# Optimization experiments

Hardware: AMD Instinct MI355X
Metric: run time of the kernel (lower is better)

Reference implementation:

```python
"""One layer of a hybrid bidirectional encoder trunk applied to two request groups that share the same weights.

Layer (post-norm, DeepNorm residual scaling alpha = (2*DEPTH)^(1/4)):
  x <- LN1(alpha*x + 0.5*SwiGLU_1(x))                 (macaron half-step FFN)
  x <- LN2(alpha*x + Mixer(x))                         (parallel gated token mixers)
  x <- LN3(alpha*x + 0.5*SwiGLU_2(x))                 (macaron half-step FFN)
Mixer: one combined input projection whose columns are partitioned into
  windowed GQA (16 q heads, 4 kv heads, head_dim 64, +/-128 window, per-head sink logit, partial rotary)
  bidirectional HGRN2 (8 heads, state 128x128, forward/backward forget gates and lower bounds)
  two per-channel sigmoid merge gates;
each branch is projected to D_MODEL, merged by the gates, then one output projection.
Inputs: x_prompt (BATCH, SEQ, D_MODEL), x_sample (DEC_BATCH, DEC_SEQ, D_MODEL).
Outputs: (y_prompt (BATCH, SEQ, D_MODEL), y_sample (DEC_BATCH, DEC_SEQ, D_MODEL)).
"""
import jax, jax.numpy as jnp
from jax import lax
import numpy as np

D_MODEL = 1024
BATCH = 16
SEQ = 4096
DEPTH = 1
DEC_BATCH = 1
DEC_SEQ = 16384

ATT_HEADS = 16
ATT_KV_HEADS = 4
ATT_HEAD_DIM = 64
ATT_GROUP = ATT_HEADS // ATT_KV_HEADS
WINDOW = 128
ATT_BLOCK = 128
ROT_DIM = ATT_HEAD_DIM // 4
ROPE_THETA = 500000.0
NEG_BIG = -1e30
HG_HEADS = 8
HG_DK = 128
HG_DV = 128
HG_CHUNK = 64
D_FF = 2816
LN_EPS = 1e-5
RMS_EPS = 1e-6
DN_ALPHA = (2.0 * DEPTH) ** 0.25
DN_BETA = (8.0 * DEPTH) ** -0.25
COL_WIDTHS = (ATT_HEADS * ATT_HEAD_DIM, ATT_KV_HEADS * ATT_HEAD_DIM, ATT_KV_HEADS * ATT_HEAD_DIM,
              HG_HEADS * HG_DK, HG_HEADS * HG_DK, HG_HEADS * HG_DK,
              HG_HEADS * HG_DV, HG_HEADS * HG_DV, D_MODEL, D_MODEL)
SPLIT_POINTS = tuple(int(s) for s in np.cumsum(COL_WIDTHS)[:-1])
D_IN_PROJ = int(sum(COL_WIDTHS))


def _layer_norm(x, g, b):
    xf = x.astype(jnp.float32)
    mu = jnp.mean(xf, axis=-1, keepdims=True)
    var = jnp.mean(jnp.square(xf - mu), axis=-1, keepdims=True)
    return ((xf - mu) * lax.rsqrt(var + LN_EPS)).astype(x.dtype) * g + b


def _swiglu(x, w_in, w_out):
    gate, up = jnp.split(x @ w_in, 2, axis=-1)
    return (jax.nn.silu(gate) * up) @ w_out


def _rope_partial(x, pos):
    half = ROT_DIM // 2
    inv = ROPE_THETA ** (-jnp.arange(half, dtype=jnp.float32) / half)
    ang = pos.astype(jnp.float32)[:, None] * inv[None, :]
    cos = jnp.cos(ang)[None, :, None, :].astype(x.dtype)
    sin = jnp.sin(ang)[None, :, None, :].astype(x.dtype)
    x1 = x[..., :half]
    x2 = x[..., half:ROT_DIM]
    return jnp.concatenate([x1 * cos - x2 * sin, x2 * cos + x1 * sin, x[..., ROT_DIM:]], axis=-1)


def _window_attention(q, k, v, sink):
    B, L = q.shape[0], q.shape[1]
    nb = L // ATT_BLOCK
    qb = q.reshape(B, nb, ATT_BLOCK, ATT_KV_HEADS, ATT_GROUP, ATT_HEAD_DIM)
    pad = ((0, 0), (ATT_BLOCK, ATT_BLOCK), (0, 0), (0, 0))
    kb = jnp.pad(k, pad).reshape(B, nb + 2, ATT_BLOCK, ATT_KV_HEADS, ATT_HEAD_DIM)
    vb = jnp.pad(v, pad).reshape(B, nb + 2, ATT_BLOCK, ATT_KV_HEADS, ATT_HEAD_DIM)
    kw = jnp.concatenate([kb[:, :-2], kb[:, 1:-1], kb[:, 2:]], axis=2)
    vw = jnp.concatenate([vb[:, :-2], vb[:, 1:-1], vb[:, 2:]], axis=2)
    qi = jnp.arange(ATT_BLOCK)[:, None]
    kj = jnp.arange(3 * ATT_BLOCK)[None, :] - ATT_BLOCK
    band = jnp.abs(kj - qi) <= WINDOW
    sink_l = sink.astype(jnp.float32).reshape(ATT_KV_HEADS, ATT_GROUP)[None, :, :, None, None]
    scale = ATT_HEAD_DIM ** -0.5

    def one_block(args):
        qn, kn, vn, n = args
        kpos = n * ATT_BLOCK + kj
        valid = band & (kpos >= 0) & (kpos < L)
        s = jnp.einsum('bqkgd,bskd->bkgqs', qn, kn).astype(jnp.float32) * scale
        s = jnp.where(valid, s, NEG_BIG)
        m = jnp.maximum(jnp.max(s, axis=-1, keepdims=True), sink_l)
        e = jnp.exp(s - m)
        p = e / (jnp.sum(e, axis=-1, keepdims=True) + jnp.exp(sink_l - m))
        return jnp.einsum('bkgqs,bskd->bqkgd', p.astype(vn.dtype), vn)

    out = lax.map(one_block, (jnp.swapaxes(qb, 0, 1), jnp.swapaxes(kw, 0, 1),
                              jnp.swapaxes(vw, 0, 1), jnp.arange(nb)))
    return jnp.swapaxes(out, 0, 1).reshape(B, L, ATT_HEADS * ATT_HEAD_DIM)


def _hgrn2_chunk_scan(q, k, v, logf):
    B, H, L, dk = q.shape
    dv = v.shape[-1]
    nc = L // HG_CHUNK
    q = q.reshape(B, H, nc, HG_CHUNK, dk)
    k = k.reshape(B, H, nc, HG_CHUNK, dk)
    v = v.reshape(B, H, nc, HG_CHUNK, dv)
    b = jnp.cumsum(logf.reshape(B, H, nc, HG_CHUNK, dk), axis=3)
    b_last = b[:, :, :, -1:, :]
    q_dec = q * jnp.exp(b)
    k_inv = k * jnp.exp(-b)
    k_end = k * jnp.exp(b_last - b)
    incl = jnp.tril(jnp.ones((HG_CHUNK, HG_CHUNK), dtype=bool))
    a = jnp.where(incl, jnp.einsum('bhnid,bhnjd->bhnij', q_dec, k_inv), 0.0)
    o_intra = jnp.einsum('bhnij,bhnje->bhnie', a, v)
    s_chunk = jnp.einsum('bhncd,bhnce->bhnde', k_end, v)
    decay = jnp.exp(b_last[:, :, :, 0, :])

    def step(s, inp):
        dec, sc = inp
        return dec[..., None] * s + sc, s

    s0 = jnp.zeros((B, H, dk, dv), jnp.float32)
    _, s_prev = lax.scan(step, s0, (jnp.moveaxis(decay, 2, 0), jnp.moveaxis(s_chunk, 2, 0)))
    s_prev = jnp.moveaxis(s_prev, 0, 2)
    o_inter = jnp.einsum('bhncd,bhnde->bhnce', q_dec, s_prev)
    return (o_intra + o_inter).reshape(B, H, L, dv)


def _hgrn2_branch(hq, hf_fwd, hf_bwd, hi, hg, lb_fwd, lb_bwd, norm_g):
    B, L = hq.shape[0], hq.shape[1]

    def heads(t):
        return t.astype(jnp.float32).reshape(B, L, HG_HEADS, -1).transpose(0, 2, 1, 3)

    q = heads(jax.nn.silu(hq))
    v = heads(hi)

    def direction(fz, lb, reverse):
        f = heads(lb + (1.0 - lb) * jax.nn.sigmoid(fz.astype(jnp.float32)))
        qq, kk, vv, lf = q, 1.0 - f, v, jnp.log(f)
        if reverse:
            qq, kk, vv, lf = (jnp.flip(t, axis=2) for t in (qq, kk, vv, lf))
        o = _hgrn2_chunk_scan(qq, kk, vv, lf)
        return jnp.flip(o, axis=2) if reverse else o

    o = direction(hf_fwd, lb_fwd, False) + direction(hf_bwd, lb_bwd, True)
    o = o * lax.rsqrt(jnp.mean(o * o, axis=-1, keepdims=True) + RMS_EPS) * norm_g.astype(jnp.float32)
    o = o.transpose(0, 2, 1, 3).reshape(B, L, HG_HEADS * HG_DV)
    return (o * jax.nn.silu(hg.astype(jnp.float32))).astype(hq.dtype)


def _mixer(x, w_in, sink, lb_fwd, lb_bwd, norm_g, w_o_attn, w_o_hgrn, w_out):
    B, L, _ = x.shape
    aq, ak, av, hq, hff, hfb, hi, hg, ga, gh = jnp.split(x @ w_in, SPLIT_POINTS, axis=-1)
    pos = jnp.arange(L)
    aq = _rope_partial(aq.reshape(B, L, ATT_HEADS, ATT_HEAD_DIM), pos)
    ak = _rope_partial(ak.reshape(B, L, ATT_KV_HEADS, ATT_HEAD_DIM), pos)
    av = av.reshape(B, L, ATT_KV_HEADS, ATT_HEAD_DIM)
    attn = _window_attention(aq, ak, av, sink) @ w_o_attn
    hgrn = _hgrn2_branch(hq, hff, hfb, hi, hg, lb_fwd, lb_bwd, norm_g) @ w_o_hgrn
    merged = jax.nn.sigmoid(ga) * attn + jax.nn.sigmoid(gh) * hgrn
    return merged @ w_out


def setup_inputs(seed: int = 0) -> dict:
    key = jax.random.key(seed)
    ks = jax.random.split(key, 20)
    f32 = jnp.float32
    nrm = lambda k, shape, s: jax.random.normal(k, shape, f32) * s
    return {
        "x_prompt": nrm(ks[0], (BATCH, SEQ, D_MODEL), 1.0),
        "x_sample": nrm(ks[1], (DEC_BATCH, DEC_SEQ, D_MODEL), 1.0),
        "ffn1_w_in": nrm(ks[2], (DEPTH, D_MODEL, 2 * D_FF), D_MODEL ** -0.5),
        "ffn1_w_out": nrm(ks[3], (DEPTH, D_FF, D_MODEL), DN_BETA * D_FF ** -0.5),
        "ln1_g": 1.0 + nrm(ks[4], (DEPTH, D_MODEL), 0.05),
        "ln1_b": nrm(ks[5], (DEPTH, D_MODEL), 0.02),
        "w_in": nrm(ks[6], (DEPTH, D_MODEL, D_IN_PROJ), D_MODEL ** -0.5),
        "attn_sink": nrm(ks[7], (DEPTH, ATT_HEADS), 0.5),
        "hgrn_lb": 1.0 + nrm(ks[8], (2, DEPTH + 1, HG_HEADS * HG_DK), 0.1),
        "hgrn_norm_g": 1.0 + nrm(ks[9], (DEPTH, HG_DV), 0.05),
        "w_o_attn": nrm(ks[10], (DEPTH, ATT_HEADS * ATT_HEAD_DIM, D_MODEL), (ATT_HEADS * ATT_HEAD_DIM) ** -0.5),
        "w_o_hgrn": nrm(ks[11], (DEPTH, HG_HEADS * HG_DV, D_MODEL), (HG_HEADS * HG_DV) ** -0.5),
        "w_out": nrm(ks[12], (DEPTH, D_MODEL, D_MODEL), DN_BETA * D_MODEL ** -0.5),
        "ln2_g": 1.0 + nrm(ks[13], (DEPTH, D_MODEL), 0.05),
        "ln2_b": nrm(ks[14], (DEPTH, D_MODEL), 0.02),
        "ffn2_w_in": nrm(ks[15], (DEPTH, D_MODEL, 2 * D_FF), D_MODEL ** -0.5),
        "ffn2_w_out": nrm(ks[16], (DEPTH, D_FF, D_MODEL), DN_BETA * D_FF ** -0.5),
        "ln3_g": 1.0 + nrm(ks[17], (DEPTH, D_MODEL), 0.05),
        "ln3_b": nrm(ks[18], (DEPTH, D_MODEL), 0.02),
    }


def reference(x_prompt, x_sample, ffn1_w_in, ffn1_w_out, ln1_g, ln1_b, w_in, attn_sink, hgrn_lb,
              hgrn_norm_g, w_o_attn, w_o_hgrn, w_out, ln2_g, ln2_b, ffn2_w_in, ffn2_w_out, ln3_g, ln3_b):
    lb_sched = jnp.cumsum(jax.nn.softmax(hgrn_lb.astype(jnp.float32), axis=1), axis=1)

    def trunk(x):
        for l in range(DEPTH):
            lb_f = lb_sched[0, l].astype(x.dtype)
            lb_b = lb_sched[1, l].astype(x.dtype)
            x = _layer_norm(DN_ALPHA * x + 0.5 * _swiglu(x, ffn1_w_in[l], ffn1_w_out[l]), ln1_g[l], ln1_b[l])
            mix = _mixer(x, w_in[l], attn_sink[l], lb_f, lb_b, hgrn_norm_g[l], w_o_attn[l], w_o_hgrn[l], w_out[l])
            x = _layer_norm(DN_ALPHA * x + mix, ln2_g[l], ln2_b[l])
            x = _layer_norm(DN_ALPHA * x + 0.5 * _swiglu(x, ffn2_w_in[l], ffn2_w_out[l]), ln3_g[l], ln3_b[l])
        return x

    y_prompt = trunk(x_prompt)
    y_sample = trunk(x_sample)
    return (y_prompt, y_sample)
```

## Files before the change

### kernel.hip

```cpp
#include <hip/hip_runtime.h>
#include <hip/hip_cooperative_groups.h>
#include <cstdio>
#include <cstdint>
namespace cg = cooperative_groups;
namespace pg8 {
#define PG8_LAS __attribute__((address_space(3)))
typedef unsigned short bf16_t;
typedef short bf16x8 __attribute__((ext_vector_type(8)));
typedef float f32x4 __attribute__((ext_vector_type(4)));
typedef unsigned u32x4 __attribute__((ext_vector_type(4)));
constexpr int BM = 256, BK = 64, HALF = 128, HTB = HALF * BK * 2  , STAGE_BYTES = 8 * HTB, NXCD = 8, WGM = 8;

__host__ __device__ __forceinline__ int lds_byte(int r, int c) { const int st = (r >> 4) * 2 + (c >> 5), rr = r & 15, cc = c & 31, ob = rr * 64 + cc * 2; return st * 1024 + (ob ^ (((ob >> 9) & 1) << 5)); }
__host__ __device__ __forceinline__ void stage_rc(int b, int& R, int& C) { const int st = b / 1024, sb = b % 1024, swz = sb ^ (((sb >> 9) & 1) << 5); R = (st >> 1) * 16 + swz / 64; C = (st & 1) * 32 + (swz % 64) / 2; }
__host__ __device__ __forceinline__ int perm32(int rho) { const int n = rho >> 4, i = rho & 15; return 8 * (i >> 2) + 4 * n + (i & 3); }

struct Unit { int pm, pn; };
struct Gemm { const bf16_t* A; const bf16_t* Bt; int M, N, K; };

struct StaticOrder {
    int nM, nN, nwg, G, c;
    __host__ __device__ void init(int M, int N, int G_, int c_) { nM = M / BM; nN = N / BM; nwg = nM * nN; G = G_; c = c_; }
    __host__ __device__ bool next(int i, Unit& u) const {
        const long L = (long)i * G + c; if (L >= nwg) return false;
// ... 144 lines not shown
        cur = nxt; cA = nA; cB = nB; ++ui;
        if constexpr (ALIGN_EPI) { if (wr == 1) PG8_BAR; }
    }
    PG8_WAIT_V(0);
    if constexpr (!ALIGN_EPI) { if (wr == 0) PG8_BAR; }
    PG8_BAR;
    if constexpr (Epi::AFTER_DRAIN) { E.fused(acc, cur, wr, wc, fr, fq, lds, wid, lane); S.done(cur); }
#undef PG8_SA
#undef PG8_SB
#undef PG8_STAGE
#undef PG8_LDA
#undef PG8_LDB
#undef PG8_MMA
#undef PG8_WAIT_V
#undef PG8_WAIT_L
#undef PG8_BAR
#undef PG8_SCHED
}
}

#define LAS __attribute__((address_space(3)))
typedef unsigned short bf16_t;
typedef float f32x4 __attribute__((ext_vector_type(4)));
typedef short bf16x8 __attribute__((ext_vector_type(8)));
typedef unsigned u32x4 __attribute__((ext_vector_type(4)));
typedef unsigned u32x2 __attribute__((ext_vector_type(2)));

constexpr int NWAVES = 8, NTHR = 512;
constexpr int DM = 1024, DFF = 2816, DPROJ = 8704;
constexpr int M_PROMPT = 65536, M_ALL = 81920, GROWS = 16384, NGROUPS = 5;
constexpr int C_AQ = 0, C_AK = 1024, C_AV = 1280, C_HQ = 1536, C_HFF = 2560, C_HFB = 3584, C_HI = 4608, C_HG = 5632, C_GA = 6656, C_GH = 7680;
constexpr float LN_EPS = 1e-5f, RMS_EPS = 1e-6f;
constexpr float DN_ALPHA = 1.189207115002721f;

constexpr size_t MiB = 1u << 20;
constexpr size_t WS_W1IN = 0, WS_W1OUT = 11 * MiB, WS_WIN = 17 * MiB, WS_WOA = 34 * MiB, WS_WOH = 36 * MiB, WS_WOUT = 38 * MiB, WS_W2IN = 40 * MiB, WS_W2OUT = 51 * MiB;
constexpr size_t WS_BAR = 60 * MiB;
constexpr size_t WS_XB = 64 * MiB;
constexpr size_t WS_H = 224 * MiB;
constexpr size_t WS_PROJ = 224 * MiB;
constexpr size_t WS_ATTO = 496 * MiB;
constexpr size_t WS_HGG = 528 * MiB;
constexpr size_t WS_SLOC = 560 * MiB;
constexpr size_t WS_DLOG = 592 * MiB;
constexpr size_t WS_OF = 594 * MiB;
constexpr size_t WS_OB = 658 * MiB;
constexpr size_t WS_T1 = 722 * MiB;
constexpr size_t WS_MRG = 786 * MiB;
constexpr size_t WS_END = 818 * MiB;
constexpr int LDS_BYTES = 147456;

struct Params { const float* in[19]; float* out; unsigned char* ws; };

__device__ __forceinline__ unsigned f2bf(float f) { unsigned u = __builtin_bit_cast(unsigned, f); return (u + 0x7fffu + ((u >> 16) & 1u)) >> 16; }
__device__ __forceinline__ unsigned pk2(float lo, float hi) { return f2bf(lo) | (f2bf(hi) << 16); }
__device__ __forceinline__ float bf2f(unsigned h) { return __builtin_bit_cast(float, h << 16); }
__device__ __forceinline__ float bflo(unsigned w) { return __builtin_bit_cast(float, w << 16); }
__device__ __forceinline__ float bfhi(unsigned w) { return __builtin_bit_cast(float, w & 0xffff0000u); }
__device__ __forceinline__ float sigmoidf_(float x) { return __builtin_amdgcn_rcpf(1.0f + __expf(-x)); }
__device__ __forceinline__ float siluf_(float x) { return x * sigmoidf_(x); }
__device__ __forceinline__ float wave_sum(float v) {
#pragma unroll
    for (int o = 1; o < 64; o <<= 1) v += __shfl_xor(v, o);
    return v;
}

#define XB_TMO      128
#define XB_XCNT(j)  (256  + 64 * (j))
#define XB_XSUB(j)  (1280 + 64 * (j))
#define XB_XGEN(j)  (2304 + 64 * (j))
#define XB_TOP      3328
#define XB_TOPGEN   3392
#define XCD_BAR_WORDS 3456
#define XB_SPIN_CAP (1u << 18)

__device__ __forceinline__ unsigned xb_ld(unsigned* p)              { return __hip_atomic_load(p, __ATOMIC_RELAXED, __HIP_MEMORY_SCOPE_AGENT); }
__device__ __forceinline__ unsigned xb_add(unsigned* p, unsigned v) { return __hip_atomic_fetch_add(p, v, __ATOMIC_RELAXED, __HIP_MEMORY_SCOPE_AGENT); }
__device__ __forceinline__ unsigned xb_xcc_id() { return (unsigned)__builtin_amdgcn_s_getreg((3 << 11) | 20) & 0xFu; }
#define XB_SPIN(cond, bar) do { unsigned _sp = 0; while (cond) { __builtin_amdgcn_s_sleep(1); \
    if ((++_sp & 255u) == 0u) { if (xb_ld(&(bar)[XB_TMO])) break; if (_sp > XB_SPIN_CAP) { atomicAdd(&(bar)[XB_TMO], 1u); break; } } } } while (0)

struct XcdBarrier {
    unsigned* bar; unsigned x;
    volatile LAS unsigned* st;
};

__device__ __forceinline__ XcdBarrier xcd_barrier_post(unsigned* bar, volatile LAS unsigned* st) {
    XcdBarrier b; b.bar = bar; b.x = xb_xcc_id(); b.st = st;
    if (threadIdx.x == 0) (void)xb_add(&bar[XB_XCNT(b.x)], 1u);
    return b;
}
__device__ __forceinline__ void xcd_barrier_complete(unsigned* bar, unsigned x, unsigned& nloc, unsigned& nx) {
    const unsigned G = gridDim.x * gridDim.y * gridDim.z;
    unsigned sum, cnt, mine, sp = 0u;
    for (;;) {
        sum = 0u; cnt = 0u; mine = 0u;
#pragma unroll
        for (unsigned j = 0; j < 16; ++j) { const unsigned c = xb_ld(&bar[XB_XCNT(j)]); sum += c; cnt += (c > 0u) ? 1u : 0u; mine = (j == x) ? c : mine; }
        if (sum == G) break;
        __builtin_amdgcn_s_sleep(1);
        if ((++sp & 255u) == 0u) { if (xb_ld(&bar[XB_TMO])) break; if (sp > XB_SPIN_CAP) { atomicAdd(&bar[XB_TMO], 1u); break; } }
    }
    nloc = mine > 0u ? mine : 1u; nx = cnt > 0u ? cnt : 1u;
}

__device__ __forceinline__ void xcd_barrier(const XcdBarrier& b) {
    asm volatile("s_waitcnt vmcnt(0)" ::: "memory");
    __syncthreads();
// ... 229 lines not shown
#pragma unroll
            for (int dt = 0; dt < 4; ++dt) o[dt] = (f32x4){0.f, 0.f, 0.f, 0.f};
#pragma unroll 1
            for (int c = c_lo; c <= c_hi; ++c) {
                f32x4 s2[2];
#pragma unroll
                for (int h = 0; h < 2; ++h) {
                    const int krow = 32 * c + 16 * h + fr;
                    const bf16x8 a0 = *(const LAS bf16x8*)(Kl + krow * KS + fq * 16), a1 = *(const LAS bf16x8*)(Kl + krow * KS + fq * 16 + 64);
                    f32x4 acc = (f32x4){0.f, 0.f, 0.f, 0.f};
                    acc = __builtin_amdgcn_mfma_f32_16x16x32_bf16(a0, qv0, acc, 0, 0, 0);
                    acc = __builtin_amdgcn_mfma_f32_16x16x32_bf16(a1, qv1, acc, 0, 0, 0);
                    s2[h] = acc;
                }
                const bool bv = (c < 4) ? vlo : ((c >= 8) ? vhi : true);
                float mx = -1e30f;
#pragma unroll
                for (int h = 0; h < 2; ++h)
#pragma unroll
                    for (int r = 0; r < 4; ++r) {
                        const int d = 32 * c + 16 * h + 4 * fq + r - 128 - qi;
                        const bool ok = bv && (d <= 128) && (d >= -128);
                        const float v = ok ? s2[h][r] * 0.125f : -1e30f;
                        s2[h][r] = v; mx = fmaxf(mx, v);
                    }
                mx = fmaxf(mx, __shfl_xor(mx, 16)); mx = fmaxf(mx, __shfl_xor(mx, 32));
                const float mnew = fmaxf(mrow, mx), alpha = __expf(mrow - mnew);
                mrow = mnew;
                float ps = 0.f;
#pragma unroll
                for (int h = 0; h < 2; ++h)
#pragma unroll
                    for (int r = 0; r < 4; ++r) { const float e = __expf(s2[h][r] - mnew); s2[h][r] = e; ps += e; }
                lsum = lsum * alpha + ps;
                u32x4 pw; pw.x = pk2(s2[0][0], s2[0][1]); pw.y = pk2(s2[0][2], s2[0][3]); pw.z = pk2(s2[1][0], s2[1][1]); pw.w = pk2(s2[1][2], s2[1][3]);
                const bf16x8 pf = __builtin_bit_cast(bf16x8, pw);
#pragma unroll
                for (int dt = 0; dt < 4; ++dt) {
                    const u32x2 v0 = *(const LAS u32x2*)(Vl + (16 * dt + fr) * VS + (32 * c + 4 * fq) * 2), v1 = *(const LAS u32x2*)(Vl + (16 * dt + fr) * VS + (32 * c + 16 + 4 * fq) * 2);
                    u32x4 vw; vw.x = v0.x; vw.y = v0.y; vw.z = v1.x; vw.w = v1.y;
                    o[dt] = o[dt] * alpha;
                    o[dt] = __builtin_amdgcn_mfma_f32_16x16x32_bf16(__builtin_bit_cast(bf16x8, vw), pf, o[dt], 0, 0, 0);
                }
            }
            lsum += __shfl_xor(lsum, 16); lsum += __shfl_xor(lsum, 32);
            const float invd = 1.0f / (lsum + __expf(snk - mrow));
            bf16_t* dst = atto + (size_t)qrow * DM + hq * 64 + 4 * fq;
#pragma unroll
            for (int dt = 0; dt < 4; ++dt) { u32x2 w; w.x = pk2(o[dt][0] * invd, o[dt][1] * invd); w.y = pk2(o[dt][2] * invd, o[dt][3] * invd); *(u32x2*)(dst + 16 * dt) = w; }
        }
    }
}

template <bool OUT>
__device__ __forceinline__ void hgrn_phase(LAS unsigned char* lds, const bf16_t* proj, const float* lbraw, float* sloc, float* dlog, float* of, float* ob, int bid, int G, int tid) {
    const int wid = tid >> 6, lane = tid & 63, fr = lane & 15, fq = lane >> 4;
    constexpr int QS = 272, TS = 144, SS = 272;
    LAS unsigned char* QD = lds;
    LAS unsigned char* KI = lds + 17408;
    LAS unsigned char* KE = lds + 34816;
    LAS unsigned char* VT = lds + 53248;
    LAS unsigned char* ST = lds + 71680;
    LAS float* QT = (LAS float*)(lds + 106496);
    LAS float* BL = (LAS float*)(lds + 108544);
    const int ch = tid & 127, tq = tid >> 7;
    for (int item = bid; item < 512; item += G) {
        const int seg = item >> 4, head = (item >> 1) & 7, dir = item & 1;
        const float a0 = lbraw[dir * 2048 + head * 128 + ch], a1 = lbraw[dir * 2048 + 1024 + head * 128 + ch];
        const float lb = 1.0f / (1.0f + expf(a1 - a0));
        f32x4 S[8];
        __syncthreads();
        if (OUT) {
            const float* sp = sloc + (size_t)item * 16384 + (16 * wid + fr) * 128 + 4 * fq;
#pragma unroll
            for (int kt = 0; kt < 8; ++kt) { S[kt] = *(const f32x4*)(sp + 16 * kt);
                u32x2 w; w.x = pk2(S[kt][0], S[kt][1]); w.y = pk2(S[kt][2], S[kt][3]); *(LAS u32x2*)(ST + (16 * wid + fr) * SS + (16 * kt + 4 * fq) * 2) = w; }
        } else {
#pragma unroll
            for (int kt = 0; kt < 8; ++kt) S[kt] = (f32x4){0.f, 0.f, 0.f, 0.f};
        }
        float dsum = 0.f;
        const int fcol = (dir ? C_HFB : C_HFF) + head * 128 + ch;
        for (int c = 0; c < 8; ++c) {
            const int c0 = seg * 512 + (dir ? 7 - c : c) * 64;
            __syncthreads();
            float bl[16], kk[16]; float run = 0.f;
#pragma unroll
            for (int e = 0; e < 16; ++e) {
                const int i = 16 * tq + e, t = dir ? c0 + 63 - i : c0 + i;
                const float fz = bf2f(proj[(size_t)t * DPROJ + fcol]);
                const float f = lb + (1.0f - lb) * sigmoidf_(fz);
                run += __logf(f); bl[e] = run; kk[e] = 1.0f - f;
            }
            QT[tq * 128 + ch] = run;
            __syncthreads();
            const float t0 = QT[ch], t1 = QT[128 + ch], t2 = QT[256 + ch], t3 = QT[384 + ch];
            const float tot = (t0 + t1) + (t2 + t3);
            const float offs = (tq > 0 ? t0 : 0.f) + (tq > 1 ? t1 : 0.f) + (tq > 2 ? t2 : 0.f);
            if (tq == 0) BL[ch] = tot;
            dsum += tot;
            unsigned kew[8], vtw[8];
#pragma unroll
            for (int e = 0; e < 16; e += 2) {
                float ke[2]; unsigned vr[2];
#pragma unroll
                for (int h = 0; h < 2; ++h) {
                    const int i = 16 * tq + e + h, t = dir ? c0 + 63 - i : c0 + i;
                    const float b = bl[e + h] + offs;
                    ke[h] = kk[e + h] * __expf(tot - b);
                    const bf16_t* rowp = proj + (size_t)t * DPROJ + head * 128 + ch;
                    vr[h] = rowp[C_HI];
                    if (OUT) {
                        const float q = siluf_(bf2f(rowp[C_HQ]));
                        *(LAS unsigned short*)(QD + i * QS + ch * 2) = (unsigned short)f2bf(q * __expf(b));
                        *(LAS unsigned short*)(KI + i * QS + ch * 2) = (unsigned short)f2bf(kk[e + h] * __expf(-b));
                    }
                }
                kew[e >> 1] = pk2(ke[0], ke[1]); vtw[e >> 1] = vr[0] | (vr[1] << 16);
            }
            *(LAS u32x4*)(KE + ch * TS + tq * 32) = (u32x4){kew[0], kew[1], kew[2], kew[3]}; *(LAS u32x4*)(KE + ch * TS + tq * 32 + 16) = (u32x4){kew[4], kew[5], kew[6], kew[7]};
            *(LAS u32x4*)(VT + ch * TS + tq * 32) = (u32x4){vtw[0], vtw[1], vtw[2], vtw[3]}; *(LAS u32x4*)(VT + ch * TS + tq * 32 + 16) = (u32x4){vtw[4], vtw[5], vtw[6], vtw[7]};
            __syncthreads();
            if (OUT) {
                const int it = wid & 3, dh = wid >> 2;
                bf16x8 qf[4];
#pragma unroll
                for (int cc = 0; cc < 4; ++cc) qf[cc] = *(const LAS bf16x8*)(QD + (16 * it + fr) * QS + (32 * cc + 8 * fq) * 2);
                f32x4 at[4];
#pragma unroll
                for (int jt = 0; jt < 4; ++jt) {
                    f32x4 a = (f32x4){0.f, 0.f, 0.f, 0.f};
#pragma unroll
                    for (int cc = 0; cc < 4; ++cc) { const bf16x8 kf = *(const LAS bf16x8*)(KI + (16 * jt + fr) * QS + (32 * cc + 8 * fq) * 2); a = __builtin_amdgcn_mfma_f32_16x16x32_bf16(kf, qf[cc], a, 0, 0, 0); }
#pragma unroll
                    for (int r = 0; r < 4; ++r) { const int j = 16 * jt + 4 * fq + r, i = 16 * it + fr; if (j > i) a[r] = 0.f; }
                    at[jt] = a;
                }
                bf16x8 pa[2];
#pragma unroll
                for (int jc = 0; jc < 2; ++jc) { u32x4 w; w.x = pk2(at[2 * jc][0], at[2 * jc][1]); w.y = pk2(at[2 * jc][2], at[2 * jc][3]); w.z = pk2(at[2 * jc + 1][0], at[2 * jc + 1][1]); w.w = pk2(at[2 * jc + 1][2], at[2 * jc + 1][3]); pa[jc] = __builtin_bit_cast(bf16x8, w); }
                const int isc = 16 * it + fr, tok = dir ? c0 + 63 - isc : c0 + isc;
                float* dst = (dir ? ob : of) + (size_t)tok * DM + head * 128 + 4 * fq;
#pragma unroll
                for (int d4 = 0; d4 < 4; ++d4) {
                    const int dt = 4 * dh + d4;
                    f32x4 o = (f32x4){0.f, 0.f, 0.f, 0.f};
#pragma unroll
                    for (int jc = 0; jc < 2; ++jc) {
                        const u32x2 v0 = *(const LAS u32x2*)(VT + (16 * dt + fr) * TS + (32 * jc + 4 * fq) * 2), v1 = *(const LAS u32x2*)(VT + (16 * dt + fr) * TS + (32 * jc + 16 + 4 * fq) * 2);
                        u32x4 vw; vw.x = v0.x; vw.y = v0.y; vw.z = v1.x; vw.w = v1.y;
                        o = __builtin_amdgcn_mfma_f32_16x16x32_bf16(__builtin_bit_cast(bf16x8, vw), pa[jc], o, 0, 0, 0);
                    }
#pragma unroll
                    for (int cc = 0; cc < 4; ++cc) { const bf16x8 sf = *(const LAS bf16x8*)(ST + (16 * dt + fr) * SS + (32 * cc + 8 * fq) * 2); o = __builtin_amdgcn_mfma_f32_16x16x32_bf16(sf, qf[cc], o, 0, 0, 0); }
                    *(f32x4*)(dst + 16 * dt) = o;
                }
                __syncthreads();
            }
            bf16x8 vf[2];
#pragma unroll
            for (int tc = 0; tc < 2; ++tc) vf[tc] = *(const LAS bf16x8*)(VT + (16 * wid + fr) * TS + (32 * tc + 8 * fq) * 2);
#pragma unroll
            for (int kt = 0; kt < 8; ++kt) {
                const f32x4 bl4 = *(const LAS f32x4*)(BL + 16 * kt + 4 * fq);
                f32x4 a = S[kt];
                a[0] *= __expf(bl4[0]); a[1] *= __expf(bl4[1]); a[2] *= __expf(bl4[2]); a[3] *= __expf(bl4[3]);
#pragma unroll
                for (int tc = 0; tc < 2; ++tc) { const bf16x8 kef = *(const LAS bf16x8*)(KE + (16 * kt + fr) * TS + (32 * tc + 8 * fq) * 2); a = __builtin_amdgcn_mfma_f32_16x16x32_bf16(kef, vf[tc], a, 0, 0, 0); }
                S[kt] = a;
                if (OUT) { u32x2 w; w.x = pk2(a[0], a[1]); w.y = pk2(a[2], a[3]); *(LAS u32x2*)(ST + (16 * wid + fr) * SS + (16 * kt + 4 * fq) * 2) = w; }
            }
        }
        if (!OUT) {
            float* sp = sloc + (size_t)item * 16384 + (16 * wid + fr) * 128 + 4 * fq;
#pragma unroll
            for (int kt = 0; kt < 8; ++kt) *(f32x4*)(sp + 16 * kt) = S[kt];
            if (tq == 0) dlog[item * 128 + ch] = dsum;
        }
    }
}

__device__ __forceinline__ void hgrn_chain_phase(float* sloc, const float* dlog, int L, int gtid, int NT) {
    const int nseg = L / 512, nseq = GROWS / L, nchain = nseq * 16;
    const int total = nchain * 4096;
    for (int idx = gtid; idx < total; idx += NT) {
        const int chain = idx >> 12, e4 = idx & 4095;
        const int sq = chain >> 4, hd = chain & 15, dir = hd & 1;
        const int dk = (e4 * 4) & 127;
        f32x4 run = (f32x4){0.f, 0.f, 0.f, 0.f};
        for (int s = 0; s < nseg; ++s) {
            const int seg = sq * nseg + (dir ? nseg - 1 - s : s);
            const int item = seg * 16 + hd;
            f32x4* sp = (f32x4*)(sloc + (size_t)item * 16384) + e4;
            const f32x4 tmp = *sp;
            const f32x4 dl = *(const f32x4*)(dlog + item * 128 + dk);
            *sp = run;
            run[0] = __expf(dl[0]) * run[0] + tmp[0]; run[1] = __expf(dl[1]) * run[1] + tmp[1]; run[2] = __expf(dl[2]) * run[2] + tmp[2]; run[3] = __expf(dl[3]) * run[3] + tmp[3];
        }
    }
}

__device__ __forceinline__ void hgrn_combine_phase(const float* of, const float* ob, const bf16_t* proj, const float* normg, bf16_t* hgg, int gw, int NGW, int lane) {
    float ng[16];
#pragma unroll
    for (int e = 0; e < 16; ++e) ng[e] = normg[(lane & 7) * 16 + e];
    for (int t = gw; t < GROWS; t += NGW) {
        const f32x4* a = (const f32x4*)(of + (size_t)t * DM + lane * 16);
        const f32x4* b = (const f32x4*)(ob + (size_t)t * DM + lane * 16);
        float o[16]; float ss = 0.f;
#pragma unroll
        for (int j = 0; j < 4; ++j) { const f32x4 x = a[j] + b[j]; o[4 * j] = x[0]; o[4 * j + 1] = x[1]; o[4 * j + 2] = x[2]; o[4 * j + 3] = x[3]; ss += (x[0] * x[0] + x[1] * x[1]) + (x[2] * x[2] + x[3] * x[3]); }
        ss += __shfl_xor(ss, 1); ss += __shfl_xor(ss, 2); ss += __shfl_xor(ss, 4);
        const float r = 1.0f / sqrtf(ss * (1.0f / 128.0f) + RMS_EPS);
        const u32x4* gp = (const u32x4*)(proj + (size_t)t * DPROJ + C_HG + lane * 16);
        const u32x4 g0 = gp[0], g1 = gp[1];
        const unsigned gwd[8] = {g0.x, g0.y, g0.z, g0.w, g1.x, g1.y, g1.z, g1.w};
        unsigned w[8];
#pragma unroll
        for (int j = 0; j < 8; ++j) { const float v0 = o[2 * j] * r * ng[2 * j] * siluf_(bflo(gwd[j])), v1 = o[2 * j + 1] * r * ng[2 * j + 1] * siluf_(bfhi(gwd[j])); w[j] = pk2(v0, v1); }
        u32x4* dp = (u32x4*)(hgg + (size_t)t * DM + lane * 16);
        dp[0] = (u32x4){w[0], w[1], w[2], w[3]}; dp[1] = (u32x4){w[4], w[5], w[6], w[7]};
    }
}

#ifndef REP_GEMM
#define REP_GEMM 1
#endif
#ifndef REP_ATTN
#define REP_ATTN 1
#endif
#ifndef REP_HG
#define REP_HG 1
#endif
#define REPEAT(n) for (int rep_ = 0; rep_ < (n); ++rep_)
__global__ void __launch_bounds__(NTHR, 2) fwd_megakernel(Params p_unused) {
    typedef const volatile Params __attribute__((address_space(4))) * KParamsPtr;
    KParamsPtr pp = (KParamsPtr)__builtin_amdgcn_kernarg_segment_ptr();
#define PIN(i) ((const float*)pp->in[i])
#define WSP(off) ((unsigned char*)pp->ws + (off))
    extern __shared__ __attribute__((aligned(16))) unsigned char lds_raw[];
    cg::grid_group grid = cg::this_grid();
    LAS unsigned char* lds = (LAS unsigned char*)lds_raw;
    const int G = gridDim.x, NGW = G * NWAVES;
    volatile LAS unsigned* bar_st = (volatile LAS unsigned*)(lds + 131072 + 512);
    if (threadIdx.x < 4) bar_st[threadIdx.x] = 0u;
    __syncthreads();
    { XcdBarrier b0 = xcd_barrier_post((unsigned*)WSP(WS_BAR), bar_st); (void)b0; }
#define GSYNC() do { XcdBarrier b_; b_.bar = (unsigned*)WSP(WS_BAR); b_.x = xb_xcc_id(); b_.st = bar_st; xcd_barrier(b_); } while (0)
#define PHASE_VARS int tid = threadIdx.x, bid = blockIdx.x; asm volatile("" : "+v"(tid)); asm volatile("" : "+s"(bid)); const int lane = tid & 63, wid = __builtin_amdgcn_readfirstlane(tid >> 6), gw = bid * NWAVES + wid; (void)lane; (void)gw;
#define xb ((bf16_t*)WSP(WS_XB))
#define hb ((bf16_t*)WSP(WS_H))
#define xres ((float*)pp->out)
#define proj ((bf16_t*)WSP(WS_PROJ))
#define atto ((bf16_t*)WSP(WS_ATTO))
#define hgg ((bf16_t*)WSP(WS_HGG))
#define sloc ((float*)WSP(WS_SLOC))
#define dlog ((float*)WSP(WS_DLOG))
#define of ((float*)WSP(WS_OF))
#define ob ((float*)WSP(WS_OB))
#define t1 ((float*)WSP(WS_T1))
#define mrg ((bf16_t*)WSP(WS_MRG))
#define WPTR(off) ((const bf16_t*)WSP(off))

    { PHASE_VARS Params p; for (int i = 0; i < 19; ++i) p.in[i] = PIN(i); p.out = (float*)pp->out; p.ws = WSP(0); prologue_phase(p, lds, gw, NGW, wid, lane); }
    grid.sync();

    REPEAT(REP_GEMM) {
        PHASE_VARS pg8::Gemm g{xb, WPTR(WS_W1IN), M_ALL, 2 * DFF, DM}; pg8::StaticOrder S; S.init(M_ALL, 2 * DFF, G, bid);
        pg8::EpiSwiGLU E{hb, DFF};
        pg8::gemm_phase<pg8::EpiSwiGLU, pg8::StaticOrder, true, true>(lds, g, S, E, tid);
    }
    GSYNC();
    REPEAT(REP_GEMM) {
        PHASE_VARS pg8::Gemm g{hb, WPTR(WS_W1OUT), M_ALL, DM, DFF}; pg8::StaticOrder S; S.init(M_ALL, DM, G, bid);
        pg8::EpiResid E{PIN(0), PIN(1), M_PROMPT, xres, DN_ALPHA, 0.5f};
        pg8::gemm_phase<pg8::EpiResid, pg8::StaticOrder, true, true>(lds, g, S, E, tid);
    }
    GSYNC();
    { PHASE_VARS ln_phase(xres, xres, xb, PIN(4), PIN(5), gw, NGW, lane); }
    GSYNC();

    for (int grp = 0; grp < NGROUPS; ++grp) {
        const int L = (grp < 4) ? 4096 : 16384;
        const size_t r0 = (size_t)grp * GROWS;
        REPEAT(REP_GEMM) {
            PHASE_VARS pg8::Gemm g{xb + r0 * DM, WPTR(WS_WIN), GROWS, DPROJ, DM}; pg8::StaticOrder S; S.init(GROWS, DPROJ, G, bid);
            pg8::EpiBf16<0> E{proj, DPROJ, nullptr, 0, 0, 1.f};
            pg8::gemm_phase<pg8::EpiBf16<0>, pg8::StaticOrder, true, true>(lds, g, S, E, tid);
        }
        GSYNC();
        REPEAT(REP_ATTN) { PHASE_VARS attn_phase(lds, proj, atto, PIN(7), L, bid, G, tid); }
        REPEAT(REP_HG) { PHASE_VARS hgrn_phase<false>(lds, proj, PIN(8), sloc, dlog, of, ob, bid, G, tid); }
        GSYNC();
        { PHASE_VARS hgrn_chain_phase(sloc, dlog, L, bid * NTHR + tid, G * NTHR); }
        GSYNC();
        REPEAT(REP_HG) { PHASE_VARS hgrn_phase<true>(lds, proj, PIN(8), sloc, dlog, of, ob, bid, G, tid); }
        GSYNC();
        REPEAT(REP_HG) { PHASE_VARS hgrn_combine_phase(of, ob, proj, PIN(9), hgg, gw, NGW, lane); }
        GSYNC();
        REPEAT(REP_GEMM) {
            PHASE_VARS pg8::Gemm g{atto, WPTR(WS_WOA), GROWS, DM, DM}; pg8::StaticOrder S; S.init(GROWS, DM, G, bid);
            pg8::EpiGate<false> E{proj + C_GA, DPROJ, t1, mrg};
            pg8::gemm_phase<pg8::EpiGate<false>, pg8::StaticOrder, true, true>(lds, g, S, E, tid);
        }
        GSYNC();
        REPEAT(REP_GEMM) {
            PHASE_VARS pg8::Gemm g{hgg, WPTR(WS_WOH), GROWS, DM, DM}; pg8::StaticOrder S; S.init(GROWS, DM, G, bid);
            pg8::EpiGate<true> E{proj + C_GH, DPROJ, t1, mrg};
            pg8::gemm_phase<pg8::EpiGate<true>, pg8::StaticOrder, true, true>(lds, g, S, E, tid);
        }
        GSYNC();
        {
            PHASE_VARS pg8::Gemm g{mrg, WPTR(WS_WOUT), GROWS, DM, DM}; pg8::StaticOrder S; S.init(GROWS, DM, G, bid);
            pg8::EpiResid E{xres + r0 * DM, xres + r0 * DM, 1 << 30, xres + r0 * DM, DN_ALPHA, 1.0f};
            pg8::gemm_phase<pg8::EpiResid, pg8::StaticOrder, true, true>(lds, g, S, E, tid);
        }
        GSYNC();
    }
    { PHASE_VARS ln_phase(xres, xres, xb, PIN(13), PIN(14), gw, NGW, lane); }
    GSYNC();

    REPEAT(REP_GEMM) {
        PHASE_VARS pg8::Gemm g{xb, WPTR(WS_W2IN), M_ALL, 2 * DFF, DM}; pg8::StaticOrder S; S.init(M_ALL, 2 * DFF, G, bid);
        pg8::EpiSwiGLU E{hb, DFF};
        pg8::gemm_phase<pg8::EpiSwiGLU, pg8::StaticOrder, true, true>(lds, g, S, E, tid);
    }
    GSYNC();
    {
        PHASE_VARS pg8::Gemm g{hb, WPTR(WS_W2OUT), M_ALL, DM, DFF}; pg8::StaticOrder S; S.init(M_ALL, DM, G, bid);
        pg8::EpiResid E{xres, xres, 1 << 30, xres, DN_ALPHA, 0.5f};
        pg8::gemm_phase<pg8::EpiResid, pg8::StaticOrder, true, true>(lds, g, S, E, tid);
    }
    GSYNC();
    { PHASE_VARS ln_phase(xres, xres, nullptr, PIN(17), PIN(18), gw, NGW, lane); }
}

extern "C" void kernel_launch(void* const* d_in, const int* in_sizes, int n_in, void* d_out, int out_size, void* d_ws, size_t ws_size, hipStream_t stream) {
    static int grid = 0;
    if (grid == 0) {
        if (n_in != 19 || out_size != M_ALL * DM || ws_size < WS_END) { fprintf(stderr, "kernel_launch: unexpected shapes (n_in %d out %d ws %zu)\n", n_in, out_size, ws_size); grid = -1; return; }
        int dev = 0, cus = 0, per_cu = 0;
        hipGetDevice(&dev);
        hipDeviceGetAttribute(&cus, hipDeviceAttributeMultiprocessorCount, dev);
        if (hipFuncSetAttribute((const void*)fwd_megakernel, hipFuncAttributeMaxDynamicSharedMemorySize, LDS_BYTES) != hipSuccess) { fprintf(stderr, "kernel_launch: hipFuncSetAttribute failed\n"); grid = -1; return; }
        if (hipOccupancyMaxActiveBlocksPerMultiprocessor(&per_cu, (const void*)fwd_megakernel, NTHR, LDS_BYTES) != hipSuccess || per_cu < 1) { fprintf(stderr, "kernel_launch: occupancy query gives %d\n", per_cu); per_cu = 1; }
        (void)hipGetLastError();
        grid = cus * 1;
        fprintf(stderr, "kernel_launch: grid %d (cus %d, per_cu %d)\n", grid, cus, per_cu);
    }
    if (grid < 0) return;
    Params p{};
// ... 8 lines not shown
```

Baseline: 7.478 ms.

## Restructure HGRN chunk phase with vectorized loads, MFMA prefix sums, transposed LDS reads

Rewrites the HGRN intra-chunk kernel. Forget-gate, q and v rows are now loaded as 16-byte vectors and prefetched one chunk ahead. The per-token cumulative log-decay is computed with MFMAs against ones and triangular masks, using a hi/lo bf16 split in log2 space, instead of a scalar scan through LDS. V and K-effective operands are read with ds_read_tr16 transposed loads rather than stored pre-transposed. It also switches bf16 packing to a hardware convert, uses exp2 in the chain phase, replaces __syncthreads with an explicit lgkmcnt-wait barrier macro, and adds repeat knobs for profiling. The costs are precision risk from bf16 log-sum MFMAs, plus more LDS use and more code complexity.

```diff
diff --git a/kernel.hip b/kernel.hip
--- a/kernel.hip
+++ b/kernel.hip
@@ -220,8 +220,10 @@
 
 struct Params { const float* in[19]; float* out; unsigned char* ws; };
 
-__device__ __forceinline__ unsigned f2bf(float f) { unsigned u = __builtin_bit_cast(unsigned, f); return (u + 0x7fffu + ((u >> 16) & 1u)) >> 16; }
-__device__ __forceinline__ unsigned pk2(float lo, float hi) { return f2bf(lo) | (f2bf(hi) << 16); }
+typedef float f32x2_t __attribute__((ext_vector_type(2)));
+typedef __bf16 bf16x2_t __attribute__((ext_vector_type(2)));
+__device__ __forceinline__ unsigned pk2(float lo, float hi) { const bf16x2_t v = __builtin_convertvector((f32x2_t){lo, hi}, bf16x2_t); return __builtin_bit_cast(unsigned, v); }
+__device__ __forceinline__ unsigned f2bf(float f) { return pk2(f, 0.f) & 0xffffu; }
 __device__ __forceinline__ float bf2f(unsigned h) { return __builtin_bit_cast(float, h << 16); }
 __device__ __forceinline__ float bflo(unsigned w) { return __builtin_bit_cast(float, w << 16); }
 __device__ __forceinline__ float bfhi(unsigned w) { return __builtin_bit_cast(float, w & 0xffff0000u); }
@@ -557,24 +559,32 @@
     }
 }
 
+typedef short s16x4 __attribute__((ext_vector_type(4)));
+__device__ __forceinline__ bf16x8 tr_pair(LAS unsigned char* a0, LAS unsigned char* a1) {
+    const s16x4 x = __builtin_amdgcn_ds_read_tr16_b64_v4i16((LAS s16x4*)a0), y = __builtin_amdgcn_ds_read_tr16_b64_v4i16((LAS s16x4*)a1);
+    return (bf16x8){x[0], x[1], x[2], x[3], y[0], y[1], y[2], y[3]};
+}
+#define LBAR() do { asm volatile("s_waitcnt lgkmcnt(0)" ::: "memory"); __builtin_amdgcn_s_barrier(); asm volatile("" ::: "memory"); } while (0)
 template <bool OUT>
 __device__ __forceinline__ void hgrn_phase(LAS unsigned char* lds, const bf16_t* proj, const float* lbraw, float* sloc, float* dlog, float* of, float* ob, int bid, int G, int tid) {
     const int wid = tid >> 6, lane = tid & 63, fr = lane & 15, fq = lane >> 4;
-    constexpr int QS = 272, TS = 144, SS = 272;
-    LAS unsigned char* QD = lds;
-    LAS unsigned char* KI = lds + 17408;
-    LAS unsigned char* KE = lds + 34816;
-    LAS unsigned char* VT = lds + 53248;
-    LAS unsigned char* ST = lds + 71680;
-    LAS float* QT = (LAS float*)(lds + 106496);
-    LAS float* BL = (LAS float*)(lds + 108544);
-    const int ch = tid & 127, tq = tid >> 7;
+    constexpr int RS = 272, TB = 64 * RS, SS = 272;
+    LAS unsigned char* T0 = lds;
+    LAS unsigned char* T1 = lds + TB;
+    LAS unsigned char* T2 = lds + 2 * TB;
+    LAS unsigned char* T3 = lds + 3 * TB;
+    LAS unsigned char* T4 = lds + 4 * TB;
+    LAS unsigned char* ST = lds + 5 * TB;
+    LAS float* BL = (LAS float*)(lds + 5 * TB + 128 * SS);
+    const int laneoff = (fr >> 2) * RS + (fr & 3) * 8;
+    const int o8 = tid & 15, i0 = tid >> 4;
     for (int item = bid; item < 512; item += G) {
         const int seg = item >> 4, head = (item >> 1) & 7, dir = item & 1;
-        const float a0 = lbraw[dir * 2048 + head * 128 + ch], a1 = lbraw[dir * 2048 + 1024 + head * 128 + ch];
-        const float lb = 1.0f / (1.0f + expf(a1 - a0));
+        float omlb8[8];
+#pragma unroll
+        for (int e = 0; e < 8; ++e) { const int chn = dir * 2048 + head * 128 + 8 * o8 + e; omlb8[e] = 1.0f - 1.0f / (1.0f + expf(lbraw[chn + 1024] - lbraw[chn])); }
         f32x4 S[8];
-        __syncthreads();
+        LBAR();
         if (OUT) {
             const float* sp = sloc + (size_t)item * 16384 + (16 * wid + fr) * 128 + 4 * fq;
 #pragma unroll
@@ -584,59 +594,101 @@
 #pragma unroll
             for (int kt = 0; kt < 8; ++kt) S[kt] = (f32x4){0.f, 0.f, 0.f, 0.f};
         }
-        float dsum = 0.f;
-        const int fcol = (dir ? C_HFB : C_HFF) + head * 128 + ch;
+        f32x4 dacc = (f32x4){0.f, 0.f, 0.f, 0.f};
+        const int fcol = (dir ? C_HFB : C_HFF);
+        u32x4 pf[2][3];
+#define HG_LOAD(cidx) do { const int c0n_ = seg * 512 + (dir ? 7 - (cidx) : (cidx)) * 64; _Pragma("unroll") for (int k_ = 0; k_ < 2; ++k_) { const int i_ = i0 + 32 * k_, t_ = dir ? c0n_ + 63 - i_ : c0n_ + i_; \
+            const bf16_t* rp_ = proj + (size_t)t_ * DPROJ + head * 128 + 8 * o8; pf[k_][0] = *(const u32x4*)(rp_ + fcol); if (OUT) pf[k_][1] = *(const u32x4*)(rp_ + C_HQ); pf[k_][2] = *(const u32x4*)(rp_ + C_HI); } } while (0)
+        HG_LOAD(0);
         for (int c = 0; c < 8; ++c) {
             const int c0 = seg * 512 + (dir ? 7 - c : c) * 64;
-            __syncthreads();
-            float bl[16], kk[16]; float run = 0.f;
-#pragma unroll
-            for (int e = 0; e < 16; ++e) {
-                const int i = 16 * tq + e, t = dir ? c0 + 63 - i : c0 + i;
-                const float fz = bf2f(proj[(size_t)t * DPROJ + fcol]);
-                const float f = lb + (1.0f - lb) * sigmoidf_(fz);
-                run += __logf(f); bl[e] = run; kk[e] = 1.0f - f;
-            }
-            QT[tq * 128 + ch] = run;
-            __syncthreads();
-            const float t0 = QT[ch], t1 = QT[128 + ch], t2 = QT[256 + ch], t3 = QT[384 + ch];
-            const float tot = (t0 + t1) + (t2 + t3);
-            const float offs = (tq > 0 ? t0 : 0.f) + (tq > 1 ? t1 : 0.f) + (tq > 2 ? t2 : 0.f);
-            if (tq == 0) BL[ch] = tot;
-            dsum += tot;
-            unsigned kew[8], vtw[8];
-#pragma unroll
-            for (int e = 0; e < 16; e += 2) {
-                float ke[2]; unsigned vr[2];
-#pragma unroll
-                for (int h = 0; h < 2; ++h) {
-                    const int i = 16 * tq + e + h, t = dir ? c0 + 63 - i : c0 + i;
-                    const float b = bl[e + h] + offs;
-                    ke[h] = kk[e + h] * __expf(tot - b);
-                    const bf16_t* rowp = proj + (size_t)t * DPROJ + head * 128 + ch;
-                    vr[h] = rowp[C_HI];
+            LBAR();
+#pragma unroll
+            for (int k = 0; k < 2; ++k) {
+                const int i = i0 + 32 * k;
+                const unsigned fw[4] = {pf[k][0].x, pf[k][0].y, pf[k][0].z, pf[k][0].w};
+                unsigned hw[4], lw[4];
+                unsigned kw[4];
+#pragma unroll
+                for (int j = 0; j < 4; ++j) {
+                    const float s0 = __builtin_amdgcn_rcpf(1.0f + __builtin_amdgcn_exp2f(bflo(fw[j]) * -1.4426950408889634f)), s1 = __builtin_amdgcn_rcpf(1.0f + __builtin_amdgcn_exp2f(bfhi(fw[j]) * -1.4426950408889634f));
+                    const float k0 = fmaf(-omlb8[2 * j], s0, omlb8[2 * j]), k1 = fmaf(-omlb8[2 * j + 1], s1, omlb8[2 * j + 1]);
+                    const float l0 = __builtin_amdgcn_logf(1.0f - k0), l1 = __builtin_amdgcn_logf(1.0f - k1);
+                    hw[j] = pk2(l0, l1);
+                    lw[j] = pk2(l0 - bflo(hw[j]), l1 - bfhi(hw[j]));
+                    kw[j] = pk2(k0, k1);
+                }
+                const int off = i * RS + o8 * 16;
+                *(LAS u32x4*)(T0 + off) = (u32x4){hw[0], hw[1], hw[2], hw[3]};
+                *(LAS u32x4*)(T1 + off) = (u32x4){lw[0], lw[1], lw[2], lw[3]};
+                *(LAS u32x4*)(T2 + off) = (u32x4){kw[0], kw[1], kw[2], kw[3]};
+                if (OUT) *(LAS u32x4*)(T3 + off) = pf[k][1];
+                *(LAS u32x4*)(T4 + off) = pf[k][2];
+            }
+            if (c < 7) HG_LOAD(c + 1);
+            LBAR();
+            {
+                bf16x8 ah[2], al[2];
+#pragma unroll
+                for (int jc = 0; jc < 2; ++jc) {
+                    const int o = (32 * jc + 8 * fq) * RS + (16 * wid) * 2 + laneoff;
+                    ah[jc] = tr_pair(T0 + o, T0 + o + 4 * RS); al[jc] = tr_pair(T1 + o, T1 + o + 4 * RS);
+                }
+                const short one = (short)0x3F80;
+                const bf16x8 ones = (bf16x8){one, one, one, one, one, one, one, one};
+                f32x4 tot = (f32x4){0.f, 0.f, 0.f, 0.f};
+#pragma unroll
+                for (int jc = 0; jc < 2; ++jc) { tot = __builtin_amdgcn_mfma_f32_16x16x32_bf16(ah[jc], ones, tot, 0, 0, 0); tot = __builtin_amdgcn_mfma_f32_16x16x32_bf16(al[jc], ones, tot, 0, 0, 0); }
+                dacc += tot;
+                f32x4 etot; etot[0] = __builtin_amdgcn_exp2f(tot[0]); etot[1] = __builtin_amdgcn_exp2f(tot[1]); etot[2] = __builtin_amdgcn_exp2f(tot[2]); etot[3] = __builtin_amdgcn_exp2f(tot[3]);
+                if (fr == 0) *(LAS f32x4*)(BL + 16 * wid + 4 * fq) = etot;
+#pragma unroll
+                for (int it = 0; it < 4; ++it) {
+                    f32x4 b = (f32x4){0.f, 0.f, 0.f, 0.f};
+#pragma unroll
+                    for (int jc = 0; jc < 2; ++jc) {
+                        if (32 * jc <= 16 * it + 15) {
+                            bf16x8 tt;
+#pragma unroll
+                            for (int jj = 0; jj < 8; ++jj) tt[jj] = (32 * jc + 8 * fq + jj <= 16 * it + fr) ? one : (short)0;
+                            b = __builtin_amdgcn_mfma_f32_16x16x32_bf16(ah[jc], tt, b, 0, 0, 0); b = __builtin_amdgcn_mfma_f32_16x16x32_bf16(al[jc], tt, b, 0, 0, 0);
+                        }
+                    }
+                    const int off = (16 * it + fr) * RS + (16 * wid + 4 * fq) * 2;
+                    const u32x2 kkw = *(const LAS u32x2*)(T2 + off);
+                    const float kk[4] = {bflo(kkw.x), bfhi(kkw.x), bflo(kkw.y), bfhi(kkw.y)};
+                    float ki[4], ke[4];
                     if (OUT) {
-                        const float q = siluf_(bf2f(rowp[C_HQ]));
-                        *(LAS unsigned short*)(QD + i * QS + ch * 2) = (unsigned short)f2bf(q * __expf(b));
-                        *(LAS unsigned short*)(KI + i * QS + ch * 2) = (unsigned short)f2bf(kk[e + h] * __expf(-b));
+                        const u32x2 qw = *(const LAS u32x2*)(T3 + off);
+                        const float q4[4] = {bflo(qw.x), bfhi(qw.x), bflo(qw.y), bfhi(qw.y)};
+                        float qd[4];
+#pragma unroll
+                        for (int r = 0; r < 4; ++r) {
+                            const float eb = __builtin_amdgcn_exp2f(b[r]), enb = __builtin_amdgcn_rcpf(eb);
+                            qd[r] = q4[r] * eb * __builtin_amdgcn_rcpf(1.0f + __builtin_amdgcn_exp2f(q4[r] * -1.4426950408889634f));
+                            ki[r] = kk[r] * enb; ke[r] = ki[r] * etot[r];
+                        }
+                        u32x2 w; w.x = pk2(qd[0], qd[1]); w.y = pk2(qd[2], qd[3]); *(LAS u32x2*)(T3 + off) = w;
+                        w.x = pk2(ki[0], ki[1]); w.y = pk2(ki[2], ki[3]); *(LAS u32x2*)(T2 + off) = w;
+                    } else {
+#pragma unroll
+                        for (int r = 0; r < 4; ++r) ke[r] = kk[r] * __builtin_amdgcn_exp2f(tot[r] - b[r]);
                     }
+                    u32x2 w; w.x = pk2(ke[0], ke[1]); w.y = pk2(ke[2], ke[3]); *(LAS u32x2*)(T0 + off) = w;
                 }
-                kew[e >> 1] = pk2(ke[0], ke[1]); vtw[e >> 1] = vr[0] | (vr[1] << 16);
-            }
-            *(LAS u32x4*)(KE + ch * TS + tq * 32) = (u32x4){kew[0], kew[1], kew[2], kew[3]}; *(LAS u32x4*)(KE + ch * TS + tq * 32 + 16) = (u32x4){kew[4], kew[5], kew[6], kew[7]};
-            *(LAS u32x4*)(VT + ch * TS + tq * 32) = (u32x4){vtw[0], vtw[1], vtw[2], vtw[3]}; *(LAS u32x4*)(VT + ch * TS + tq * 32 + 16) = (u32x4){vtw[4], vtw[5], vtw[6], vtw[7]};
-            __syncthreads();
+            }
+            LBAR();
             if (OUT) {
                 const int it = wid & 3, dh = wid >> 2;
                 bf16x8 qf[4];
 #pragma unroll
-                for (int cc = 0; cc < 4; ++cc) qf[cc] = *(const LAS bf16x8*)(QD + (16 * it + fr) * QS + (32 * cc + 8 * fq) * 2);
+                for (int cc = 0; cc < 4; ++cc) qf[cc] = *(const LAS bf16x8*)(T3 + (16 * it + fr) * RS + (32 * cc + 8 * fq) * 2);
                 f32x4 at[4];
 #pragma unroll
                 for (int jt = 0; jt < 4; ++jt) {
                     f32x4 a = (f32x4){0.f, 0.f, 0.f, 0.f};
 #pragma unroll
-                    for (int cc = 0; cc < 4; ++cc) { const bf16x8 kf = *(const LAS bf16x8*)(KI + (16 * jt + fr) * QS + (32 * cc + 8 * fq) * 2); a = __builtin_amdgcn_mfma_f32_16x16x32_bf16(kf, qf[cc], a, 0, 0, 0); }
+                    for (int cc = 0; cc < 4; ++cc) { const bf16x8 kf = *(const LAS bf16x8*)(T2 + (16 * jt + fr) * RS + (32 * cc + 8 * fq) * 2); a = __builtin_amdgcn_mfma_f32_16x16x32_bf16(kf, qf[cc], a, 0, 0, 0); }
 #pragma unroll
                     for (int r = 0; r < 4; ++r) { const int j = 16 * jt + 4 * fq + r, i = 16 * it + fr; if (j > i) a[r] = 0.f; }
                     at[jt] = a;
@@ -652,35 +704,36 @@
                     f32x4 o = (f32x4){0.f, 0.f, 0.f, 0.f};
 #pragma unroll
                     for (int jc = 0; jc < 2; ++jc) {
-                        const u32x2 v0 = *(const LAS u32x2*)(VT + (16 * dt + fr) * TS + (32 * jc + 4 * fq) * 2), v1 = *(const LAS u32x2*)(VT + (16 * dt + fr) * TS + (32 * jc + 16 + 4 * fq) * 2);
-                        u32x4 vw; vw.x = v0.x; vw.y = v0.y; vw.z = v1.x; vw.w = v1.y;
-                        o = __builtin_amdgcn_mfma_f32_16x16x32_bf16(__builtin_bit_cast(bf16x8, vw), pa[jc], o, 0, 0, 0);
+                        const int ov = (32 * jc + 4 * fq) * RS + (16 * dt) * 2 + laneoff;
+                        const bf16x8 vfr = tr_pair(T4 + ov, T4 + ov + 16 * RS);
+                        o = __builtin_amdgcn_mfma_f32_16x16x32_bf16(vfr, pa[jc], o, 0, 0, 0);
                     }
 #pragma unroll
                     for (int cc = 0; cc < 4; ++cc) { const bf16x8 sf = *(const LAS bf16x8*)(ST + (16 * dt + fr) * SS + (32 * cc + 8 * fq) * 2); o = __builtin_amdgcn_mfma_f32_16x16x32_bf16(sf, qf[cc], o, 0, 0, 0); }
                     *(f32x4*)(dst + 16 * dt) = o;
                 }
-                __syncthreads();
+                LBAR();
             }
             bf16x8 vf[2];
 #pragma unroll
-            for (int tc = 0; tc < 2; ++tc) vf[tc] = *(const LAS bf16x8*)(VT + (16 * wid + fr) * TS + (32 * tc + 8 * fq) * 2);
+            for (int tc = 0; tc < 2; ++tc) { const int ov = (32 * tc + 8 * fq) * RS + (16 * wid) * 2 + laneoff; vf[tc] = tr_pair(T4 + ov, T4 + ov + 4 * RS); }
 #pragma unroll
             for (int kt = 0; kt < 8; ++kt) {
                 const f32x4 bl4 = *(const LAS f32x4*)(BL + 16 * kt + 4 * fq);
                 f32x4 a = S[kt];
-                a[0] *= __expf(bl4[0]); a[1] *= __expf(bl4[1]); a[2] *= __expf(bl4[2]); a[3] *= __expf(bl4[3]);
-#pragma unroll
-                for (int tc = 0; tc < 2; ++tc) { const bf16x8 kef = *(const LAS bf16x8*)(KE + (16 * kt + fr) * TS + (32 * tc + 8 * fq) * 2); a = __builtin_amdgcn_mfma_f32_16x16x32_bf16(kef, vf[tc], a, 0, 0, 0); }
+                a = a * bl4;
+#pragma unroll
+                for (int tc = 0; tc < 2; ++tc) { const int ok = (32 * tc + 8 * fq) * RS + (16 * kt) * 2 + laneoff; const bf16x8 kef = tr_pair(T0 + ok, T0 + ok + 4 * RS); a = __builtin_amdgcn_mfma_f32_16x16x32_bf16(kef, vf[tc], a, 0, 0, 0); }
                 S[kt] = a;
                 if (OUT) { u32x2 w; w.x = pk2(a[0], a[1]); w.y = pk2(a[2], a[3]); *(LAS u32x2*)(ST + (16 * wid + fr) * SS + (16 * kt + 4 * fq) * 2) = w; }
             }
         }
+#undef HG_LOAD
         if (!OUT) {
             float* sp = sloc + (size_t)item * 16384 + (16 * wid + fr) * 128 + 4 * fq;
 #pragma unroll
             for (int kt = 0; kt < 8; ++kt) *(f32x4*)(sp + 16 * kt) = S[kt];
-            if (tq == 0) dlog[item * 128 + ch] = dsum;
+            if (fr == 0) *(f32x4*)(dlog + item * 128 + 16 * wid + 4 * fq) = dacc;
         }
     }
 }
@@ -700,7 +753,7 @@
             const f32x4 tmp = *sp;
             const f32x4 dl = *(const f32x4*)(dlog + item * 128 + dk);
             *sp = run;
-            run[0] = __expf(dl[0]) * run[0] + tmp[0]; run[1] = __expf(dl[1]) * run[1] + tmp[1]; run[2] = __expf(dl[2]) * run[2] + tmp[2]; run[3] = __expf(dl[3]) * run[3] + tmp[3];
+            run[0] = __builtin_amdgcn_exp2f(dl[0]) * run[0] + tmp[0]; run[1] = __builtin_amdgcn_exp2f(dl[1]) * run[1] + tmp[1]; run[2] = __builtin_amdgcn_exp2f(dl[2]) * run[2] + tmp[2]; run[3] = __builtin_amdgcn_exp2f(dl[3]) * run[3] + tmp[3];
         }
     }
 }
@@ -736,6 +789,21 @@
 #endif
 #ifndef REP_HG
 #define REP_HG 1
+#endif
+#ifndef REP_HG1
+#define REP_HG1 REP_HG
+#endif
+#ifndef REP_HG3
+#define REP_HG3 REP_HG
+#endif
+#ifndef REP_HGC
+#define REP_HGC REP_HG
+#endif
+#ifndef REP_LN
+#define REP_LN 1
+#endif
+#ifndef REP_PRO
+#define REP_PRO 1
 #endif
 #define REPEAT(n) for (int rep_ = 0; rep_ < (n); ++rep_)
 __global__ void __launch_bounds__(NTHR, 2) fwd_megakernel(Params p_unused) {
@@ -767,7 +835,7 @@
 #define mrg ((bf16_t*)WSP(WS_MRG))
 #define WPTR(off) ((const bf16_t*)WSP(off))
 
-    { PHASE_VARS Params p; for (int i = 0; i < 19; ++i) p.in[i] = PIN(i); p.out = (float*)pp->out; p.ws = WSP(0); prologue_phase(p, lds, gw, NGW, wid, lane); }
+    REPEAT(REP_PRO) { PHASE_VARS Params p; for (int i = 0; i < 19; ++i) p.in[i] = PIN(i); p.out = (float*)pp->out; p.ws = WSP(0); prologue_phase(p, lds, gw, NGW, wid, lane); }
     grid.sync();
 
     REPEAT(REP_GEMM) {
@@ -795,13 +863,13 @@
         }
         GSYNC();
         REPEAT(REP_ATTN) { PHASE_VARS attn_phase(lds, proj, atto, PIN(7), L, bid, G, tid); }
-        REPEAT(REP_HG) { PHASE_VARS hgrn_phase<false>(lds, proj, PIN(8), sloc, dlog, of, ob, bid, G, tid); }
+        REPEAT(REP_HG1) { PHASE_VARS hgrn_phase<false>(lds, proj, PIN(8), sloc, dlog, of, ob, bid, G, tid); }
         GSYNC();
         { PHASE_VARS hgrn_chain_phase(sloc, dlog, L, bid * NTHR + tid, G * NTHR); }
         GSYNC();
-        REPEAT(REP_HG) { PHASE_VARS hgrn_phase<true>(lds, proj, PIN(8), sloc, dlog, of, ob, bid, G, tid); }
+        REPEAT(REP_HG3) { PHASE_VARS hgrn_phase<true>(lds, proj, PIN(8), sloc, dlog, of, ob, bid, G, tid); }
         GSYNC();
-        REPEAT(REP_HG) { PHASE_VARS hgrn_combine_phase(of, ob, proj, PIN(9), hgg, gw, NGW, lane); }
+        REPEAT(REP_HGC) { PHASE_VARS hgrn_combine_phase(of, ob, proj, PIN(9), hgg, gw, NGW, lane); }
         GSYNC();
         REPEAT(REP_GEMM) {
             PHASE_VARS pg8::Gemm g{atto, WPTR(WS_WOA), GROWS, DM, DM}; pg8::StaticOrder S; S.init(GROWS, DM, G, bid);
```

Result: faster. 6.960 ms (-6.9%).
